# Kernel tuning notes

Measured on AMD Instinct MI355X. Metric: run time of the kernel, lower is better.

The kernel has to match this reference:

```python
import math
import jax, jax.numpy as jnp
from jax import lax
import numpy as np


D_MODEL = 1024
BATCH = 32
SEQ = 2048
DEPTH = 2
DEC_BATCH = 8
DEC_SEQ = 32
PAST_LEN = 1024

CHUNK = 64
Q_BLOCK = 128
DA_HEADS = 4
DA_HD = 64
DA_QK = 2 * DA_HD
DA_VD = 2 * DA_HD
DA_WIDTH = DA_HEADS * DA_VD
M_HEADS = 4
M_HD = 128
M_WIDTH = M_HEADS * M_HD
CONV_W = 4
D_FF = -(-8 * D_MODEL // (3 * 256)) * 256
IN_SIZES = (DA_HEADS * DA_QK, DA_HEADS * DA_QK, DA_WIDTH, 2 * M_WIDTH, M_WIDTH, 2 * M_HEADS, M_WIDTH)
IN_COLS = int(sum(IN_SIZES))
IN_SPLITS = tuple(int(v) for v in np.cumsum(IN_SIZES)[:-1])
ALPHA = (2 * DEPTH) ** 0.25
BETA = (8 * DEPTH) ** -0.25
LN_EPS = 1e-5
F32 = jnp.float32


def layer_norm(x, g=None, b=None):
    xf = x.astype(F32)
    mu = xf.mean(-1, keepdims=True)
    var = jnp.mean(jnp.square(xf - mu), -1, keepdims=True)
    y = (xf - mu) * lax.rsqrt(var + LN_EPS)
    if g is not None:
        y = y * g.astype(F32) + b.astype(F32)
    return y.astype(x.dtype)


def head_norm(h, g, center):
    hf = h.astype(F32)
    if center:
        hf = hf - hf.mean(-1, keepdims=True)
    y = hf * lax.rsqrt(jnp.mean(hf * hf, -1, keepdims=True) + LN_EPS)
    return y.reshape(*h.shape[:-2], -1) * g.astype(F32)


def alibi_slopes(n):
    return jnp.asarray([2.0 ** (-8.0 * (i + 1) / n) for i in range(n)], F32)


def diff_attention(q, k, v, q_pos, k_pos, lam):
    s = jnp.einsum('bqhcd,bkhcd->bhcqk', q.astype(F32), k.astype(F32)) * (DA_HD ** -0.5)
    dist = jnp.abs(q_pos[:, None] - k_pos[None, :]).astype(F32)
    bias = -alibi_slopes(DA_HEADS)[:, None, None, None] * dist
    visible = (k_pos[None, :] // CHUNK) <= (q_pos[:, None] // CHUNK)
    s = jnp.where(visible, s + bias, -jnp.inf)
    p = jax.nn.softmax(s, axis=-1)
    w = p[:, :, 0] - lam * p[:, :, 1]
    return jnp.einsum('bhqk,bkhd->bqhd', w, v.astype(F32))


def diff_attention_prompt(q, k, v, lam):
    B, S = q.shape[0], q.shape[1]
    nblk = S // Q_BLOCK
    k_pos = jnp.arange(S)
    qb = q.reshape(B, nblk, Q_BLOCK, *q.shape[2:]).swapaxes(0, 1)

    def one_block(args):
        q_blk, i = args
        q_pos = i * Q_BLOCK + jnp.arange(Q_BLOCK)
        return diff_attention(q_blk, k, v, q_pos, k_pos, lam)

    out = lax.map(one_block, (qb, jnp.arange(nblk)))
    return out.swapaxes(0, 1).reshape(B, S, DA_HEADS, DA_VD)


def mlstm_chunk(state, inp):
    C, n, m = state
    q, k, v, ig, lf = inp
    L = q.shape[1]
    b = jnp.cumsum(lf, axis=1)
    Dm = b[:, :, None, :] - b[:, None, :, :] + ig[:, None, :, :]
    causal = jnp.tril(jnp.ones((L, L), dtype=bool))
    Dm = jnp.where(causal[None, :, :, None], Dm, -jnp.inf)
    inter = b + m[:, None, :]
    m_t = jnp.maximum(inter, Dm.max(axis=2))
    w_intra = jnp.exp(Dm - m_t[:, :, None, :])
    w_inter = jnp.exp(inter - m_t)
    qk = jnp.einsum('bthd,bshd->btsh', q, k) * w_intra
    num = jnp.einsum('btsh,bshd->bthd', qk, v) + w_inter[..., None] * jnp.einsum('bhvd,bthd->bthv', C, q)
    den = qk.sum(axis=2) + w_inter * jnp.einsum('bhd,bthd->bth', n, q)
    h = num / jnp.maximum(jnp.abs(den), jnp.exp(-m_t))[..., None]
    bL = b[:, -1]
    dec_s = bL[:, None, :] - b + ig
    m_new = jnp.maximum(bL + m, dec_s.max(axis=1))
    ws = jnp.exp(dec_s - m_new[:, None, :])
    wc = jnp.exp(bL + m - m_new)
    C_new = wc[..., None, None] * C + jnp.einsum('bsh,bshv,bshd->bhvd', ws, v, k)
    n_new = wc[..., None] * n + jnp.einsum('bsh,bshd->bhd', ws, k)
    return (C_new, n_new, m_new), h


def mlstm_prompt(q, k, v, ig, lf):
    B, S = q.shape[0], q.shape[1]
    nc = S // CHUNK

    def chunks(a):
        return a.reshape(B, nc, CHUNK, *a.shape[2:]).swapaxes(0, 1)

    init = (jnp.zeros((B, M_HEADS, M_HD, M_HD), F32), jnp.zeros((B, M_HEADS, M_HD), F32),
            jnp.zeros((B, M_HEADS), F32))
    state, h = lax.scan(mlstm_chunk, init, (chunks(q), chunks(k), chunks(v), chunks(ig), chunks(lf)))
    return h.swapaxes(0, 1).reshape(B, S, M_HEADS, M_HD), state


def causal_conv(u, buf, w, b):
    T = u.shape[1]
    full = jnp.concatenate([buf.astype(u.dtype), u], axis=1)
    y = b
    for j in range(CONV_W):
        y = y + full[:, j:j + T] * w[j]
    return jax.nn.silu(y), full[:, -(CONV_W - 1):]


def trunk_layer(x, c, layer, attend, recur, conv_buf,
                w_ada, b_ada, w_in, b_if, conv_w, conv_b, lam_p, da_norm_w, m_norm_w,
                w_br_a, w_br_b, w_gate, b_gate, w_o, ln1_g, ln1_b, w_gu, w_down, ln2_g, ln2_b):
    B, T, _ = x.shape
    mod = jnp.einsum('bd,de->be', jax.nn.silu(c), w_ada) + b_ada
    sh1, sc1, g1, sh2, sc2, g2 = jnp.split(mod[:, None, :], 6, axis=-1)
    h = layer_norm(x) * (1 + sc1) + sh1
    z = jnp.einsum('btd,de->bte', h, w_in)
    a_q, a_k, a_v, m_qk, m_v, m_if, m_o = jnp.split(z, IN_SPLITS, axis=-1)
    aq = a_q.reshape(B, T, DA_HEADS, 2, DA_HD)
    ak = a_k.reshape(B, T, DA_HEADS, 2, DA_HD)
    av = a_v.reshape(B, T, DA_HEADS, DA_VD)
    lam_init = 0.8 - 0.6 * math.exp(-0.3 * layer)
    lp = lam_p.astype(F32)
    lam = jnp.exp(jnp.sum(lp[0] * lp[1])) - jnp.exp(jnp.sum(lp[2] * lp[3])) + lam_init
    a_out = attend(aq, ak, av, lam)
    qk_c, conv_state = causal_conv(m_qk, conv_buf, conv_w, conv_b)
    mq, mk = jnp.split(qk_c, 2, axis=-1)
    mq = mq.reshape(B, T, M_HEADS, M_HD).astype(F32)
    mk = mk.reshape(B, T, M_HEADS, M_HD).astype(F32) * (M_HD ** -0.5)
    mv = m_v.reshape(B, T, M_HEADS, M_HD).astype(F32)
    gates = (m_if + b_if).astype(F32)
    ig = gates[..., :M_HEADS]
    lf = jax.nn.log_sigmoid(gates[..., M_HEADS:])
    m_out, m_state = recur(mq, mk, mv, ig, lf)
    a_n = head_norm(a_out, da_norm_w, False) * (1.0 - lam_init)
    m_n = head_norm(m_out, m_norm_w, True) * jax.nn.sigmoid(m_o.astype(F32))
    y_a = a_n.astype(x.dtype) @ w_br_a
    y_b = m_n.astype(x.dtype) @ w_br_b
    g_a, g_b = jnp.split(jax.nn.sigmoid(h @ w_gate + b_gate), 2, axis=-1)
    mix = (g_a * y_a + g_b * y_b) @ w_o
    x = layer_norm(ALPHA * x + (1 + g1) * mix, ln1_g, ln1_b)
    h2 = layer_norm(x) * (1 + sc2) + sh2
    gt, up = jnp.split(h2 @ w_gu, 2, axis=-1)
    ffn = (jax.nn.silu(gt) * up) @ w_down
    x = layer_norm(ALPHA * x + (1 + g2) * ffn, ln2_g, ln2_b)
    k_rows = ak.reshape(B, T, DA_HEADS, DA_QK)
    return x.astype(c.dtype), k_rows, av, m_state, conv_state


def setup_inputs(seed: int = 0) -> dict:
    key = jax.random.key(seed)
    ks = iter(jax.random.split(key, 48))

    def nrm(shape, s):
        return jax.random.normal(next(ks), shape, F32) * s

    col_scale = np.ones((IN_COLS,), np.float32)
    off = np.cumsum((0,) + IN_SIZES)
    col_scale[off[2]:off[3]] = BETA
    col_scale[off[4]:off[5]] = BETA
    b_if = jnp.concatenate([nrm((DEPTH, M_HEADS), 0.1),
                            jnp.broadcast_to(jnp.linspace(3.0, 6.0, M_HEADS), (DEPTH, M_HEADS)) + nrm((DEPTH, M_HEADS), 0.1)], -1)
    return {
        'x_prompt': nrm((BATCH, SEQ, D_MODEL), 1.0),
        'x_sample': nrm((DEC_BATCH, DEC_SEQ, D_MODEL), 1.0),
        'c_prompt': nrm((BATCH, D_MODEL), 1.0),
        'c_sample': nrm((DEC_BATCH, D_MODEL), 1.0),
        'cache_attn_k': nrm((DEPTH, DEC_BATCH, PAST_LEN, DA_HEADS, DA_QK), 1.0),
        'cache_attn_v': nrm((DEPTH, DEC_BATCH, PAST_LEN, DA_HEADS, DA_VD), 0.5),
        'state_mlstm_C': nrm((DEPTH, DEC_BATCH, M_HEADS, M_HD, M_HD), 0.3),
        'state_mlstm_n': nrm((DEPTH, DEC_BATCH, M_HEADS, M_HD), 0.3),
        'state_mlstm_m': nrm((DEPTH, DEC_BATCH, M_HEADS), 1.0),
        'state_mlstm_conv': nrm((DEPTH, DEC_BATCH, CONV_W - 1, 2 * M_WIDTH), 1.0),
        'w_ada': nrm((DEPTH, D_MODEL, 6 * D_MODEL), 0.2 * D_MODEL ** -0.5),
        'b_ada': nrm((DEPTH, 6 * D_MODEL), 0.01),
        'w_in': nrm((DEPTH, D_MODEL, IN_COLS), D_MODEL ** -0.5) * jnp.asarray(col_scale),
        'b_if': b_if,
        'conv_w': nrm((DEPTH, CONV_W, 2 * M_WIDTH), CONV_W ** -0.5),
        'conv_b': nrm((DEPTH, 2 * M_WIDTH), 0.01),
        'lam_p': nrm((DEPTH, 4, DA_HD), 0.1),
        'da_norm_w': 1.0 + nrm((DEPTH, DA_WIDTH), 0.02),
        'm_norm_w': 1.0 + nrm((DEPTH, M_WIDTH), 0.02),
        'w_br_a': nrm((DEPTH, DA_WIDTH, D_MODEL), BETA * DA_WIDTH ** -0.5),
        'w_br_b': nrm((DEPTH, M_WIDTH, D_MODEL), BETA * M_WIDTH ** -0.5),
        'w_gate': nrm((DEPTH, D_MODEL, 2 * D_MODEL), D_MODEL ** -0.5),
        'b_gate': nrm((DEPTH, 2 * D_MODEL), 0.01),
        'w_o': nrm((DEPTH, D_MODEL, D_MODEL), BETA * D_MODEL ** -0.5),
        'ln1_g': 1.0 + nrm((DEPTH, D_MODEL), 0.02),
        'ln1_b': nrm((DEPTH, D_MODEL), 0.01),
        'w_gu': nrm((DEPTH, D_MODEL, 2 * D_FF), D_MODEL ** -0.5),
        'w_down': nrm((DEPTH, D_FF, D_MODEL), BETA * D_FF ** -0.5),
        'ln2_g': 1.0 + nrm((DEPTH, D_MODEL), 0.02),
        'ln2_b': nrm((DEPTH, D_MODEL), 0.01),
    }


def reference(x_prompt, x_sample, c_prompt, c_sample, cache_attn_k, cache_attn_v,
              state_mlstm_C, state_mlstm_n, state_mlstm_m, state_mlstm_conv,
              w_ada, b_ada, w_in, b_if, conv_w, conv_b, lam_p, da_norm_w, m_norm_w,
              w_br_a, w_br_b, w_gate, b_gate, w_o, ln1_g, ln1_b, w_gu, w_down, ln2_g, ln2_b):
    xp, xs = x_prompt, x_sample
    Bp = xp.shape[0]
    Bs, Ts = xs.shape[0], xs.shape[1]
    P = cache_attn_k.shape[2]
    kp_l, vp_l, Cp_l, np_l, mp_l, cvp_l = [], [], [], [], [], []
    ks_l, vs_l, Cs_l, ns_l, ms_l, cvs_l = [], [], [], [], [], []
    for l in range(DEPTH):
        weights = (w_ada[l], b_ada[l], w_in[l], b_if[l], conv_w[l], conv_b[l], lam_p[l], da_norm_w[l],
                   m_norm_w[l], w_br_a[l], w_br_b[l], w_gate[l], b_gate[l], w_o[l], ln1_g[l], ln1_b[l],
                   w_gu[l], w_down[l], ln2_g[l], ln2_b[l])
        conv0 = jnp.zeros((Bp, CONV_W - 1, 2 * M_WIDTH), xp.dtype)
        xp, k_new, v_new, (C_f, n_f, m_f), cv = trunk_layer(
            xp, c_prompt, l, diff_attention_prompt, mlstm_prompt, conv0, *weights)
        kp_l.append(k_new); vp_l.append(v_new); Cp_l.append(C_f); np_l.append(n_f); mp_l.append(m_f); cvp_l.append(cv)

        ck = cache_attn_k[l].reshape(Bs, P, DA_HEADS, 2, DA_HD)
        cvv = cache_attn_v[l]

        def attend_sample(q, k, v, lam, ck=ck, cvv=cvv):
            k_all = jnp.concatenate([ck.astype(k.dtype), k], axis=1)
            v_all = jnp.concatenate([cvv.astype(v.dtype), v], axis=1)
# ... rest of the reference not shown
```

## Files before the change

### kernel.hip

```cpp
#include <hip/hip_runtime.h>
#include <hip/hip_cooperative_groups.h>
#include <cstdio>
namespace cg = cooperative_groups;

#define DI __device__ __forceinline__
typedef unsigned short u16;
using bf16x8 = __attribute__((ext_vector_type(8))) short;
using f32x16 = __attribute__((ext_vector_type(16))) float;
#define MFMA(a, b, c) __builtin_amdgcn_mfma_f32_32x32x16_bf16((a), (b), (c), 0, 0, 0)

constexpr int TOKP = 65536, TOKS = 256, TOK = 65792;
constexpr int NTHR = 512;
constexpr float LN_EPS = 1e-5f;
constexpr float ALPHA = 1.41421356237f;
constexpr float LOG2E = 1.44269504089f;

constexpr size_t WS_WT_IN   = 0;
constexpr size_t WS_WT_GATE = WS_WT_IN + 2ull * 3584 * 1024 * 2;
constexpr size_t WS_WT_BRA  = WS_WT_GATE + 2ull * 2048 * 1024 * 2;
constexpr size_t WS_WT_BRB  = WS_WT_BRA + 2ull * 1024 * 512 * 2;
constexpr size_t WS_WT_O    = WS_WT_BRB + 2ull * 1024 * 512 * 2;
constexpr size_t WS_WT_GU   = WS_WT_O + 2ull * 1024 * 1024 * 2;
constexpr size_t WS_WT_DOWN = WS_WT_GU + 2ull * 5632 * 1024 * 2;
constexpr size_t WS_MOD     = WS_WT_DOWN + 2ull * 1024 * 2816 * 2;
constexpr size_t WS_GATES   = WS_MOD + 2ull * 40 * 6144 * 4;
constexpr size_t WS_CTR     = WS_GATES + (size_t)TOK * 8 * 4;
constexpr size_t WS_KS      = WS_CTR + 4096;
constexpr size_t WS_VTS     = WS_KS + 2ull * 8 * 1056 * 512 * 2 + 65536;
constexpr size_t WS_MQKT_S  = WS_VTS + 2ull * 8 * 512 * 1056 * 2 + 65536;
constexpr size_t WS_MVT_S   = WS_MQKT_S + 8ull * 1024 * 32 * 2;
constexpr size_t WS_H       = WS_MVT_S + 8ull * 512 * 32 * 2;
constexpr size_t WS_AN      = WS_H;
constexpr size_t WS_MN      = WS_H + (size_t)TOK * 512 * 2;
constexpr size_t WS_ZQ      = WS_H + (size_t)TOK * 1024 * 2;
constexpr size_t WS_KB      = WS_ZQ + (size_t)TOK * 512 * 2;
constexpr size_t WS_VTP     = WS_KB + (size_t)TOKP * 512 * 2;
constexpr size_t WS_MQKT_P  = WS_VTP + 32ull * 512 * 2048 * 2;
constexpr size_t WS_MVT_P   = WS_MQKT_P + 32ull * 1024 * 2048 * 2;
constexpr size_t WS_MO      = WS_MVT_P + 32ull * 512 * 2048 * 2;
constexpr size_t WS_G       = WS_MO + (size_t)TOK * 512 * 2;
constexpr size_t WS_END     = WS_G + (size_t)TOK * 2048 * 2;
constexpr size_t WS_MIX     = WS_ZQ;
constexpr size_t WS_ACT     = WS_ZQ;

constexpr size_t O_YP  = 0;
constexpr size_t O_YS  = O_YP + (size_t)TOKP * 1024;
constexpr size_t O_KP  = O_YS + (size_t)TOKS * 1024;
constexpr size_t O_VP  = O_KP + 2ull * TOKP * 512;
constexpr size_t O_KSM = O_VP + 2ull * TOKP * 512;
constexpr size_t O_VSM = O_KSM + 2ull * TOKS * 512;
constexpr size_t O_CP  = O_VSM + 2ull * TOKS * 512;
constexpr size_t O_NP  = O_CP + 2ull * 32 * 4 * 128 * 128;
constexpr size_t O_MP  = O_NP + 2ull * 32 * 4 * 128;
constexpr size_t O_CVP = O_MP + 2ull * 32 * 4;
constexpr size_t O_CS  = O_CVP + 2ull * 32 * 3 * 1024;
constexpr size_t O_NS  = O_CS + 2ull * 8 * 4 * 128 * 128;
constexpr size_t O_MS  = O_NS + 2ull * 8 * 4 * 128;
constexpr size_t O_CVS = O_MS + 2ull * 8 * 4;

constexpr int LDS_BYTES = 148480;

struct Params {
  const float* in[30];
  float* out;
  unsigned char* ws;
};

DI u16 f2bf(float x) { unsigned u = __float_as_uint(x); u += 0x7fffu + ((u >> 16) & 1u); return (u16)(u >> 16); }
DI float bf2f(unsigned v) { return __uint_as_float(v << 16); }
typedef __bf16 bf16x2_t __attribute__((ext_vector_type(2)));
typedef float f32x2_t __attribute__((ext_vector_type(2)));
DI unsigned pack2(float a, float b) {
  f32x2_t v = {a, b};
  return __builtin_bit_cast(unsigned, __builtin_convertvector(v, bf16x2_t));
}
DI float bflo(unsigned v) { return __uint_as_float(v << 16); }
DI float bfhi(unsigned v) { return __uint_as_float(v & 0xffff0000u); }
DI float sigmoidf_(float x) { return 1.f / (1.f + __expf(-x)); }
DI float siluf_(float x) { return x / (1.f + __expf(-x)); }
DI float fexp2(float x) { return __builtin_amdgcn_exp2f(x); }
DI int otid() { int t = threadIdx.x; asm volatile("" : "+v"(t)); return t; }
DI float shx(float v, int mask, int lane) { return __int_as_float(__builtin_amdgcn_ds_bpermute(((lane ^ mask) & 63) << 2, __float_as_int(v))); }
DI float shidx(float v, int src, int lane) { (void)lane; return __int_as_float(__builtin_amdgcn_ds_bpermute((src & 63) << 2, __float_as_int(v))); }
DI int crow(int i, int h) { return (i & 3) + 8 * (i >> 2) + 4 * h; }
DI bf16x8 pack8(const f32x16& x, int s) {
  uint4 u;
  u.x = pack2(x[8 * s + 0], x[8 * s + 1]); u.y = pack2(x[8 * s + 2], x[8 * s + 3]);
  u.z = pack2(x[8 * s + 4], x[8 * s + 5]); u.w = pack2(x[8 * s + 6], x[8 * s + 7]);
  return __builtin_bit_cast(bf16x8, u);
}
DI void zero16(f32x16& a) {
#pragma unroll
  for (int i = 0; i < 16; ++i) a[i] = 0.f;
}
DI int batch_of_row(int row) { return row < TOKP ? (row >> 11) : 32 + ((row - TOKP) >> 5); }

constexpr int GS_STRIDE = 144;
constexpr int GS_STAGE = 512 * GS_STRIDE;
constexpr int GS_BASE = 64;

DI void gemm_mainloop(f32x16 (&acc)[4][2], const u16* __restrict__ A, int lda, const u16* __restrict__ Wt, int ldw, int K,
                      int m0, int n0, unsigned char* smem) {
  const int tid = otid(), lane = tid & 63, w = tid >> 6;
  const int wm = w >> 2, wn = w & 3, r = lane & 31, h = lane >> 5;
  const int lrow = tid >> 3, lcc = tid & 7;
  const u16* ap = A + (size_t)(m0 + lrow) * lda + lcc * 8;
  const int bn = n0 + 2 * (lrow & 31) + ((lrow >> 5) & 1);
  const u16* bp = Wt + (size_t)bn * ldw + lcc * 8;
  const size_t astep = (size_t)64 * lda, bstep = (size_t)64 * ldw;
  unsigned char* sbase = smem + GS_BASE;
// ... 80 lines not shown
#define WAIT_V(n) asm volatile("s_waitcnt vmcnt(" #n ")" ::: "memory")
#define RAWBAR() do { asm volatile("s_waitcnt lgkmcnt(0)" ::: "memory"); __builtin_amdgcn_s_barrier(); asm volatile("" ::: "memory"); } while (0)
#define BAR0() do { asm volatile("" ::: "memory"); __builtin_amdgcn_s_barrier(); asm volatile("" ::: "memory"); } while (0)
#define H_DMA(slotp) do { const char* gsrc_ = (isB ? bp : ap) + goff; unsigned char* ld_ = (slotp) + wu * 4096;            \
    __builtin_amdgcn_global_load_lds((const unsigned*)(gsrc_), (unsigned*)(ld_), 16, 0, 0);                                  \
    __builtin_amdgcn_global_load_lds((const unsigned*)(gsrc_ + st1), (unsigned*)(ld_ + 1024), 16, 0, 0);                     \
    __builtin_amdgcn_global_load_lds((const unsigned*)(gsrc_ + st2), (unsigned*)(ld_ + 2048), 16, 0, 0);                     \
    __builtin_amdgcn_global_load_lds((const unsigned*)(gsrc_ + st2 + st1), (unsigned*)(ld_ + 3072), 16, 0, 0); } while (0)
#define H_READ(sl) do { _Pragma("unroll") for (int mi = 0; mi < 4; ++mi) {                                                   \
      fa[0][mi] = *(const bf16x8*)((sl) + aoff + mi * 2048 + c0); fa[1][mi] = *(const bf16x8*)((sl) + aoff + mi * 2048 + c1); } \
    fb[0][0] = *(const bf16x8*)((sl) + boff + c0); fb[1][0] = *(const bf16x8*)((sl) + boff + c1);                            \
    fb[0][1] = *(const bf16x8*)((sl) + boff + 2048 + c0); fb[1][1] = *(const bf16x8*)((sl) + boff + 2048 + c1); } while (0)
#define H_MMA() do { _Pragma("unroll") for (int ks = 0; ks < 2; ++ks) { _Pragma("unroll") for (int mi = 0; mi < 4; ++mi) {  \
      acc[mi][0] = MFMA(fa[ks][mi], fb[ks][0], acc[mi][0]);                                                       \
      acc[mi][1] = MFMA(fa[ks][mi], fb[ks][1], acc[mi][1]); } } } while (0)
  const char *ap, *bp;
  {
    const u16 *ta, *tb;
    int it0 = 0;
    asm volatile("" : "+s"(it0));
    if (!ptrs(it0, ta, tb)) return;
    ap = (const char*)ta; bp = (const char*)tb;
  }
  H_DMA(sbase); ap += 64; bp += 64;
  H_DMA(sbase + SLOT); ap += 64; bp += 64;
  for (int it = 0;; ++it) {
    f32x16 acc[4][2];
#pragma unroll
    for (int a = 0; a < 4; ++a)
#pragma unroll
      for (int b = 0; b < 2; ++b) zero16(acc[a][b]);
    H_DMA(sbase + 2 * SLOT); ap += 64; bp += 64;
    WAIT_V(4);
    BAR0();
    if (wm == 1) BAR0();
    int rs = 0;
#pragma unroll 1
    for (int hh = 0; hh < nh; ++hh) {
      bf16x8 fa[2][4], fb[2][2];
      const int rem = nh - 2 - hh;
      H_READ(sbase + rs * SLOT);
      if (hh + 3 < nh) { H_DMA(sbase + ((rs + 3) & 3) * SLOT); ap += 64; bp += 64; }
      if (wm == 1) {
        if (rem >= 2) WAIT_V(8); else if (rem == 1) WAIT_V(4); else WAIT_V(0);
      }
      __builtin_amdgcn_sched_barrier(0);
      RAWBAR();
      __builtin_amdgcn_sched_barrier(0);
      H_MMA();
      __builtin_amdgcn_sched_barrier(0);
      if (wm == 0) {
        if (rem >= 2) WAIT_V(8); else if (rem == 1) WAIT_V(4); else WAIT_V(0);
      }
      BAR0();
      rs = (rs + 1) & 3;
    }
    if (wm == 0) BAR0();
    bool more;
    {
      const u16 *ta, *tb;
      more = ptrs(it + 1, ta, tb);
      if (more) {
        ap = (const char*)ta; bp = (const char*)tb;
        H_DMA(sbase); ap += 64; bp += 64;
        H_DMA(sbase + SLOT); ap += 64; bp += 64;
      }
    }
    epi(it, acc);
    if (!more) break;
  }
#undef WAIT_V
#undef RAWBAR
#undef BAR0
#undef H_DMA
#undef H_READ
#undef H_MMA
}

DI int map_row(int maptype, int s) {
  if (maptype == 1) return s < 3072 ? s : (s < 3080 ? -1 : s - 8);
  if (maptype == 2) return s < 2816 ? 2 * s : 2 * (s - 2816) + 1;
  return s;
}
DI void transpose_task(const float* __restrict__ src, int Nsrc, u16* __restrict__ dst, int dld, int maptype, int kt, int nt,
                       unsigned char* smem) {
  float* tile = (float*)(smem + 64);
  const int tid = otid();
  const int k0 = kt * 64, s0 = nt * 64;
#pragma unroll
  for (int i = 0; i < 2; ++i) {
    const int kr = (tid >> 4) + 32 * i, nc = (tid & 15) * 4;
    float4 v = make_float4(0.f, 0.f, 0.f, 0.f);
    if (s0 + nc < Nsrc) v = *(const float4*)(src + (size_t)(k0 + kr) * Nsrc + s0 + nc);
    tile[kr * 65 + nc + 0] = v.x; tile[kr * 65 + nc + 1] = v.y; tile[kr * 65 + nc + 2] = v.z; tile[kr * 65 + nc + 3] = v.w;
  }
  __syncthreads();
  {
    const int n = tid >> 3, kc = (tid & 7) * 8;
    const int s = s0 + n;
    const int dr = (s < Nsrc) ? map_row(maptype, s) : -1;
    if (dr >= 0) {
      uint4 o;
      o.x = pack2(tile[(kc + 0) * 65 + n], tile[(kc + 1) * 65 + n]);
      o.y = pack2(tile[(kc + 2) * 65 + n], tile[(kc + 3) * 65 + n]);
      o.z = pack2(tile[(kc + 4) * 65 + n], tile[(kc + 5) * 65 + n]);
      o.w = pack2(tile[(kc + 6) * 65 + n], tile[(kc + 7) * 65 + n]);
      *(uint4*)(dst + (size_t)dr * dld + k0 + kc) = o;
    }
  }
  __syncthreads();
}

DI void adaln_task(const Params& p, int task, unsigned char* smem) {
  const int bhalf = task & 1, cg_ = (task >> 1) % 96, l = (task >> 1) / 96;
  float* cs = (float*)(smem + 64);
  float* red = (float*)(smem + 64 + 20 * 1024 * 4);
  const int tid = otid();
  const float* cp = p.in[2]; const float* csm = p.in[3];
  for (int idx = tid; idx < 20 * 1024; idx += NTHR) {
    const int bb = idx >> 10, d = idx & 1023, b = bhalf * 20 + bb;
    const float c = b < 32 ? cp[b * 1024 + d] : csm[(b - 32) * 1024 + d];
    cs[idx] = siluf_(c);
  }
  __syncthreads();
  const int dseg = tid >> 6, e = cg_ * 64 + (tid & 63);
  const float* wp = p.in[10] + ((size_t)l * 1024 + dseg * 128) * 6144 + e;
  float acc[20];
#pragma unroll
  for (int i = 0; i < 20; ++i) acc[i] = 0.f;
  for (int d = 0; d < 128; ++d) {
    const float wv = wp[(size_t)d * 6144];
    const float* c0 = cs + dseg * 128 + d;
#pragma unroll
    for (int i = 0; i < 20; ++i) acc[i] += c0[i * 1024] * wv;
  }
#pragma unroll
  for (int i = 0; i < 20; ++i) red[(dseg * 20 + i) * 64 + (tid & 63)] = acc[i];
  __syncthreads();
  float* mod = (float*)(p.ws + WS_MOD);
  for (int idx = tid; idx < 20 * 64; idx += NTHR) {
    const int bb = idx >> 6, ec = idx & 63;
    float s = 0.f;
#pragma unroll
    for (int q = 0; q < 8; ++q) s += red[(q * 20 + bb) * 64 + ec];
    const int ee = cg_ * 64 + ec;
    mod[((size_t)l * 40 + bhalf * 20 + bb) * 6144 + ee] = s + p.in[11][l * 6144 + ee];
  }
  __syncthreads();
}

DI void prologue(const Params& p, unsigned char* smem) {
  const int WT_TASKS_L = 912 + 512 + 128 + 128 + 256 + 1408 + 704;
  const int N_WT = 2 * WT_TASKS_L;
  const int N_ADA = 384, N_CK = 512, N_CV = 2048;
  const int total = N_WT + N_ADA + N_CK + N_CV;
  for (int task = blockIdx.x; task < total; task += gridDim.x) {
    if (task < N_WT) {
      const int l = task / WT_TASKS_L; int t = task % WT_TASKS_L;
      if (t < 912) { transpose_task(p.in[12] + (size_t)l * 1024 * 3592, 3592, (u16*)(p.ws + WS_WT_IN) + (size_t)l * 3584 * 1024, 1024, 1, t / 57, t % 57, smem); continue; }
      t -= 912;
      if (t < 512) { transpose_task(p.in[21] + (size_t)l * 1024 * 2048, 2048, (u16*)(p.ws + WS_WT_GATE) + (size_t)l * 2048 * 1024, 1024, 0, t / 32, t % 32, smem); continue; }
      t -= 512;
      if (t < 128) { transpose_task(p.in[19] + (size_t)l * 512 * 1024, 1024, (u16*)(p.ws + WS_WT_BRA) + (size_t)l * 1024 * 512, 512, 0, t / 16, t % 16, smem); continue; }
      t -= 128;
      if (t < 128) { transpose_task(p.in[20] + (size_t)l * 512 * 1024, 1024, (u16*)(p.ws + WS_WT_BRB) + (size_t)l * 1024 * 512, 512, 0, t / 16, t % 16, smem); continue; }
      t -= 128;
      if (t < 256) { transpose_task(p.in[23] + (size_t)l * 1024 * 1024, 1024, (u16*)(p.ws + WS_WT_O) + (size_t)l * 1024 * 1024, 1024, 0, t / 16, t % 16, smem); continue; }
      t -= 256;
      if (t < 1408) { transpose_task(p.in[26] + (size_t)l * 1024 * 5632, 5632, (u16*)(p.ws + WS_WT_GU) + (size_t)l * 5632 * 1024, 1024, 2, t / 88, t % 88, smem); continue; }
      t -= 1408;
      transpose_task(p.in[27] + (size_t)l * 2816 * 1024, 1024, (u16*)(p.ws + WS_WT_DOWN) + (size_t)l * 1024 * 2816, 2816, 0, t / 16, t % 16, smem);
    } else if (task < N_WT + N_ADA) {
      adaln_task(p, task - N_WT, smem);
    } else if (task < N_WT + N_ADA + N_CK) {
      const int t = task - N_WT - N_ADA;
      const float4* src = (const float4*)p.in[4];
      u16* dst = (u16*)(p.ws + WS_KS);
#pragma unroll
      for (int i = 0; i < 8; ++i) {
        const size_t f4 = (size_t)t * 4096 + i * 512 + otid();
        const float4 v = src[f4];
        const size_t e = f4 * 4;
        const size_t lb = e / (1024 * 512), rem = e % (1024 * 512);
        uint2 o; o.x = pack2(v.x, v.y); o.y = pack2(v.z, v.w);
        *(uint2*)(dst + lb * (1056 * 512) + rem) = o;
      }
    } else {
      const int t = task - N_WT - N_ADA - N_CK;
      const int lb = t >> 7, tt = t & 127;
      transpose_task(p.in[5] + (size_t)lb * 1024 * 512, 512, (u16*)(p.ws + WS_VTS) + (size_t)lb * 512 * 1056, 1056, 0, tt >> 3, tt & 7, smem);
    }
  }
}

DI float wave_sum(float v, int lane) {
#pragma unroll
  for (int off = 32; off >= 1; off >>= 1) v += shx(v, off, lane);
  return v;
}
DI void ln_pass(const Params& p, int mode, int l, unsigned char* smem) {
  const int tid = otid();
  const int lane = tid & 63, w = tid >> 6;
  const bool first = mode != 0;
  const bool second = (mode != 2) || (l + 1 < 2);
  const bool gates = (mode == 0) || (mode == 2 && l + 1 < 2);
  const int lm = (mode == 2) ? l + 1 : l;
  const int shi = (mode == 1) ? 3 : 0;
  const float* lng = (mode == 1) ? p.in[24] + l * 1024 : p.in[28] + l * 1024;
  const float* lnb = (mode == 1) ? p.in[25] + l * 1024 : p.in[29] + l * 1024;
  const float* mod = (const float*)(p.ws + WS_MOD);
  u16* H = (u16*)(p.ws + WS_H);
  float* gout = (float*)(p.ws + WS_GATES);
  float* wl = (float*)(smem + 64);
  float bif[8];
  if (gates) {
    const float* wi = p.in[12] + (size_t)lm * 1024 * 3592 + 3072;
    for (int idx = tid; idx < 8192; idx += NTHR) {
      const int c = idx >> 3, j = idx & 7;
      wl[j * 1024 + c] = wi[(size_t)c * 3592 + j];
    }
#pragma unroll
    for (int j = 0; j < 8; ++j) bif[j] = p.in[13][lm * 8 + j];
  }
  __syncthreads();
  float lg[16], lb[16];
  if (first) {
#pragma unroll
    for (int i = 0; i < 4; ++i) {
      const float4 g = *(const float4*)(lng + i * 256 + lane * 4);
      const float4 b = *(const float4*)(lnb + i * 256 + lane * 4);
      lg[i * 4] = g.x; lg[i * 4 + 1] = g.y; lg[i * 4 + 2] = g.z; lg[i * 4 + 3] = g.w;
      lb[i * 4] = b.x; lb[i * 4 + 1] = b.y; lb[i * 4 + 2] = b.z; lb[i * 4 + 3] = b.w;
    }
  }
  auto process = [&](int row, float (&v)[16], const float (&msh)[16], const float (&msc)[16]) {
    float* xr = p.out + (size_t)row * 1024;
    if (first) {
      float s = 0.f;
#pragma unroll
      for (int i = 0; i < 16; ++i) s += v[i];
      const float mean = wave_sum(s, lane) * (1.f / 1024.f);
      float q = 0.f;
#pragma unroll
      for (int i = 0; i < 16; ++i) { v[i] -= mean; q += v[i] * v[i]; }
      const float rstd = rsqrtf(wave_sum(q, lane) * (1.f / 1024.f) + LN_EPS);
#pragma unroll
      for (int i = 0; i < 4; ++i) {
#pragma unroll
        for (int e = 0; e < 4; ++e) v[i * 4 + e] = v[i * 4 + e] * rstd * lg[i * 4 + e] + lb[i * 4 + e];
        *(float4*)(xr + i * 256 + lane * 4) = make_float4(v[i * 4 + 0], v[i * 4 + 1], v[i * 4 + 2], v[i * 4 + 3]);
      }
    }
    if (second) {
      float s = 0.f;
#pragma unroll
      for (int i = 0; i < 16; ++i) s += v[i];
      const float mean = wave_sum(s, lane) * (1.f / 1024.f);
      float q = 0.f;
#pragma unroll
      for (int i = 0; i < 16; ++i) { v[i] -= mean; q += v[i] * v[i]; }
      const float rstd = rsqrtf(wave_sum(q, lane) * (1.f / 1024.f) + LN_EPS);
#pragma unroll
      for (int i = 0; i < 4; ++i) {
#pragma unroll
        for (int e = 0; e < 4; ++e) v[i * 4 + e] = v[i * 4 + e] * rstd * msc[i * 4 + e] + msh[i * 4 + e];
        uint2 o; o.x = pack2(v[i * 4 + 0], v[i * 4 + 1]); o.y = pack2(v[i * 4 + 2], v[i * 4 + 3]);
        *(uint2*)(H + (size_t)row * 1024 + i * 256 + lane * 4) = o;
      }
      if (gates) {
        float g8[8];
#pragma unroll
        for (int j = 0; j < 8; ++j) {
          float s2 = 0.f;
#pragma unroll
          for (int i = 0; i < 4; ++i) {
            const float4 wv = *(const float4*)(wl + j * 1024 + i * 256 + lane * 4);
            s2 += v[i * 4] * wv.x + v[i * 4 + 1] * wv.y + v[i * 4 + 2] * wv.z + v[i * 4 + 3] * wv.w;
          }
          g8[j] = wave_sum(s2, lane) + bif[j];
        }
        if (lane == 0) {
          *(float4*)(gout + (size_t)row * 8) = make_float4(g8[0], g8[1], g8[2], g8[3]);
          *(float4*)(gout + (size_t)row * 8 + 4) = make_float4(g8[4], g8[5], g8[6], g8[7]);
        }
      }
    }
  };
  auto load_mod = [&](int row, float (&msh)[16], float (&msc)[16]) {
    const float* mb = mod + ((size_t)lm * 40 + batch_of_row(row)) * 6144;
#pragma unroll
    for (int i = 0; i < 4; ++i) {
      const float4 sh = *(const float4*)(mb + shi * 1024 + i * 256 + lane * 4);
      const float4 sc = *(const float4*)(mb + (shi + 1) * 1024 + i * 256 + lane * 4);
      msh[i * 4] = sh.x; msh[i * 4 + 1] = sh.y; msh[i * 4 + 2] = sh.z; msh[i * 4 + 3] = sh.w;
      msc[i * 4] = 1.f + sc.x; msc[i * 4 + 1] = 1.f + sc.y; msc[i * 4 + 2] = 1.f + sc.z; msc[i * 4 + 3] = 1.f + sc.w;
    }
  };
  for (int chunk = blockIdx.x * 8 + w; chunk < TOKP / 32; chunk += gridDim.x * 8) {
    const int row0 = chunk * 32;
    float msh[16], msc[16];
    if (second) load_mod(row0, msh, msc);
    const float* src0 = (mode == 0) ? p.in[0] + (size_t)row0 * 1024 : p.out + (size_t)row0 * 1024;
    float4 nx0 = *(const float4*)(src0 + lane * 4), nx1 = *(const float4*)(src0 + 256 + lane * 4);
    float4 nx2 = *(const float4*)(src0 + 512 + lane * 4), nx3 = *(const float4*)(src0 + 768 + lane * 4);
    for (int ri = 0; ri < 32; ++ri) {
      float v[16];
      v[0] = nx0.x; v[1] = nx0.y; v[2] = nx0.z; v[3] = nx0.w; v[4] = nx1.x; v[5] = nx1.y; v[6] = nx1.z; v[7] = nx1.w;
      v[8] = nx2.x; v[9] = nx2.y; v[10] = nx2.z; v[11] = nx2.w; v[12] = nx3.x; v[13] = nx3.y; v[14] = nx3.z; v[15] = nx3.w;
      {
        const float* sn = src0 + (size_t)(ri < 31 ? ri + 1 : 31) * 1024;
        nx0 = *(const float4*)(sn + lane * 4); nx1 = *(const float4*)(sn + 256 + lane * 4);
        nx2 = *(const float4*)(sn + 512 + lane * 4); nx3 = *(const float4*)(sn + 768 + lane * 4);
      }
      __builtin_amdgcn_sched_barrier(0);
      process(row0 + ri, v, msh, msc);
    }
  }
  if (w == 0) {
    for (int row = TOKP + blockIdx.x; row < TOK; row += gridDim.x) {
      float msh[16], msc[16];
      if (second) load_mod(row, msh, msc);
      const float* src = (mode == 0) ? p.in[1] + (size_t)(row - TOKP) * 1024 : p.out + (size_t)row * 1024;
      float v[16];
#pragma unroll
      for (int i = 0; i < 4; ++i) {
        const float4 t = *(const float4*)(src + i * 256 + lane * 4);
        v[i * 4 + 0] = t.x; v[i * 4 + 1] = t.y; v[i * 4 + 2] = t.z; v[i * 4 + 3] = t.w;
      }
      process(row, v, msh, msc);
    }
  }
}


// ... 191 lines not shown
  const int tid = otid(), lane = tid & 63, w = tid >> 6;
  const int wm = w >> 2, wn = w & 3, r = lane & 31, h = lane >> 5;
  const u16* G = (const u16*)(p.ws + WS_G);
  u16* MIX = (u16*)(p.ws + WS_MIX);
  float* stg = (float*)(smem + GS_BASE + GS_STAGE);
  const int NT = 4, MT = 256;
  auto ptrs = [&](int it, const u16*& ap, const u16*& bp) -> bool {
    int mt, nt;
    if (!tile_of(it >> 1, MT, NT, mt, nt)) return false;
    const int half = it & 1;
    ap = (const u16*)(p.ws + (half ? WS_MN : WS_AN)) + (size_t)(mt * 256) * 512;
    bp = (const u16*)(p.ws + (half ? WS_WT_BRB : WS_WT_BRA)) + (size_t)l * 1024 * 512 + (size_t)(nt * 256) * 512;
    return true;
  };
  auto epi = [&](int it, f32x16 (&acc)[4][2]) {
    const int tid = otid(), lane = tid & 63, w = tid >> 6;
    const int wm = w >> 2, wn = w & 3, r = lane & 31, h = lane >> 5;
    int mt, nt;
    tile_of(it >> 1, MT, NT, mt, nt);
    const int half = it & 1;
    const int m0 = mt * 256, n0 = nt * 256;
#pragma unroll
    for (int mi = 0; mi < 4; ++mi) {
      __syncthreads();
      stage_rm(acc[mi][0], acc[mi][1], stg, wm, wn, r, h);
      __syncthreads();
#pragma unroll 1
      for (int q = 0; q < 4; ++q) {
        const int cid = q * NTHR + tid, lr = cid >> 5, c8 = (cid & 31) * 8;
        const float4 v0 = *(const float4*)(stg + lr * EP_LD + c8);
        const float4 v1 = *(const float4*)(stg + lr * EP_LD + c8 + 4);
        const int row = grow_of(m0, mi, lr), n = n0 + c8;
        const uint4 g = *(const uint4*)(G + (size_t)row * 2048 + half * 1024 + n);
        float4 o0 = make_float4(bflo(g.x) * v0.x, bfhi(g.x) * v0.y, bflo(g.y) * v0.z, bfhi(g.y) * v0.w);
        float4 o1 = make_float4(bflo(g.z) * v1.x, bfhi(g.z) * v1.y, bflo(g.w) * v1.z, bfhi(g.w) * v1.w);
        uint4* mp = (uint4*)(MIX + (size_t)row * 1024 + n);
        if (half) {
          const uint4 pr = *mp;
          o0.x += bflo(pr.x); o0.y += bfhi(pr.x); o0.z += bflo(pr.y); o0.w += bfhi(pr.y);
          o1.x += bflo(pr.z); o1.y += bfhi(pr.z); o1.z += bflo(pr.w); o1.w += bfhi(pr.w);
        }
        *mp = pack8f(o0, o1);
      }
    }
    __syncthreads();
  };
  gemm_stream(512, 512, 512, smem, ptrs, epi);
  {
    const int tid2 = otid(), lane = tid2 & 63, w = tid2 >> 6, r = lane & 31, h = lane >> 5;
    float* red = (float*)(smem + 64);
    for (int mtile = blockIdx.x; mtile < 256; mtile += gridDim.x) {
      const int row0 = TOKP + (mtile >> 5) * 32, n0 = (mtile & 31) * 32;
      f32x16 pa, pb;
      zero16(pa); zero16(pb);
      micro_partial(pa, (const u16*)(p.ws + WS_AN), 512, (const u16*)(p.ws + WS_WT_BRA) + (size_t)l * 1024 * 512, 512, 512, row0, n0, w, r, h);
      micro_partial(pb, (const u16*)(p.ws + WS_MN), 512, (const u16*)(p.ws + WS_WT_BRB) + (size_t)l * 1024 * 512, 512, 512, row0, n0, w, r, h);
      __syncthreads();
      micro_reduce_store(pa, red, w, lane);
      micro_reduce_store(pb, red + 8192, w, lane);
      __syncthreads();
#pragma unroll
      for (int q = 0; q < 2; ++q) {
        const int i = w + 8 * q;
        const float sa = micro_sum(red, i, lane), sb = micro_sum(red + 8192, i, lane);
        const int row = row0 + crow(i, h), n = n0 + r;
        const float ga = bf2f(G[(size_t)row * 2048 + n]), gb = bf2f(G[(size_t)row * 2048 + 1024 + n]);
        MIX[(size_t)row * 1024 + n] = f2bf(ga * sa + gb * sb);
      }
    }
    __syncthreads();
  }
}

DI void phase_res(const Params& p, int l, int mode, unsigned char* smem) {
  const int tid = otid(), lane = tid & 63, w = tid >> 6;
  const int wm = w >> 2, wn = w & 3, r = lane & 31, h = lane >> 5;
  const float* mod = (const float*)(p.ws + WS_MOD);
  float* stg = (float*)(smem + GS_BASE + GS_STAGE);
  const int NT = 4, MT = 256;
  const int K = (mode == 0) ? 1024 : 2816;
  const u16* Ab = (const u16*)(p.ws + (mode == 0 ? WS_MIX : WS_ACT));
  const u16* Wb = (mode == 0) ? (const u16*)(p.ws + WS_WT_O) + (size_t)l * 1024 * 1024 : (const u16*)(p.ws + WS_WT_DOWN) + (size_t)l * 1024 * 2816;
  const int gi = (mode == 0) ? 2 : 5;
  auto ptrs = [&](int it, const u16*& ap, const u16*& bp) -> bool {
    int mt, nt;
    if (!tile_of(it, MT, NT, mt, nt)) return false;
    ap = Ab + (size_t)(mt * 256) * K;
    bp = Wb + (size_t)(nt * 256) * K;
    return true;
  };
  auto epi = [&](int it, f32x16 (&acc)[4][2]) {
    const int tid = otid(), lane = tid & 63, w = tid >> 6;
    const int wm = w >> 2, wn = w & 3, r = lane & 31, h = lane >> 5;
    int mt, nt;
    tile_of(it, MT, NT, mt, nt);
    const int m0 = mt * 256, n0 = nt * 256;
#pragma unroll
    for (int mi = 0; mi < 4; ++mi) {
      __syncthreads();
      stage_rm(acc[mi][0], acc[mi][1], stg, wm, wn, r, h);
      __syncthreads();
#pragma unroll 1
      for (int q = 0; q < 8; ++q) {
        const int cid = q * NTHR + tid, lr = cid >> 6, c4 = (cid & 63) * 4;
        const float4 v = *(const float4*)(stg + lr * EP_LD + c4);
        const int row = grow_of(m0, mi, lr), n = n0 + c4;
        const int b = batch_of_row(row);
        const float4 gg = *(const float4*)(mod + ((size_t)l * 40 + b) * 6144 + gi * 1024 + n);
        float* xr = p.out + (size_t)row * 1024 + n;
        const float* xs = (mode == 0 && l == 0) ? (row < TOKP ? p.in[0] + (size_t)row * 1024 + n : p.in[1] + (size_t)(row - TOKP) * 1024 + n) : xr;
        const float4 xv = *(const float4*)xs;
        *(float4*)xr = make_float4(ALPHA * xv.x + (1.f + gg.x) * v.x, ALPHA * xv.y + (1.f + gg.y) * v.y,
                                   ALPHA * xv.z + (1.f + gg.z) * v.z, ALPHA * xv.w + (1.f + gg.w) * v.w);
      }
    }
    __syncthreads();
  };
  gemm_stream(K, K, K, smem, ptrs, epi);
  {
    const int tid2 = otid(), lane = tid2 & 63, w = tid2 >> 6, r = lane & 31, h = lane >> 5;
    float* red = (float*)(smem + 64);
    for (int mtile = blockIdx.x; mtile < 256; mtile += gridDim.x) {
      const int row0 = TOKP + (mtile >> 5) * 32, n0 = (mtile & 31) * 32;
      f32x16 pa;
      zero16(pa);
      micro_partial(pa, Ab, K, Wb, K, K, row0, n0, w, r, h);
      __syncthreads();
      micro_reduce_store(pa, red, w, lane);
      __syncthreads();
#pragma unroll
      for (int q = 0; q < 2; ++q) {
        const int i = w + 8 * q;
        const float sa = micro_sum(red, i, lane);
        const int row = row0 + crow(i, h), n = n0 + r;
        const float gg = mod[((size_t)l * 40 + batch_of_row(row)) * 6144 + gi * 1024 + n];
        float* xr = p.out + (size_t)row * 1024 + n;
        const float xv = (mode == 0 && l == 0) ? p.in[1][(size_t)(row - TOKP) * 1024 + n] : *xr;
        *xr = ALPHA * xv + (1.f + gg) * sa;
      }
    }
    __syncthreads();
  }
}

DI void phase_gu(const Params& p, int l, unsigned char* smem) {
  const int tid = otid(), lane = tid & 63, w = tid >> 6;
  const int wm = w >> 2, wn = w & 3, r = lane & 31, h = lane >> 5;
  u16* ACT = (u16*)(p.ws + WS_ACT);
  const u16* Hh = (const u16*)(p.ws + WS_H);
  const u16* Wb = (const u16*)(p.ws + WS_WT_GU) + (size_t)l * 5632 * 1024;
  float* stg = (float*)(smem + GS_BASE + GS_STAGE);
  const int NT = 22, MT = 257;
  auto ptrs = [&](int it, const u16*& ap, const u16*& bp) -> bool {
    int mt, nt;
    if (!tile_of(it, MT, NT, mt, nt)) return false;
    ap = Hh + (size_t)(mt * 256) * 1024;
    bp = Wb + (size_t)(nt * 256) * 1024;
    return true;
  };
  auto epi = [&](int it, f32x16 (&acc)[4][2]) {
    const int tid = otid(), lane = tid & 63, w = tid >> 6;
    const int wm = w >> 2, wn = w & 3, r = lane & 31, h = lane >> 5;
    int mt, nt;
    tile_of(it, MT, NT, mt, nt);
    const int m0 = mt * 256, n0 = nt * 256;
#pragma unroll
    for (int mi = 0; mi < 4; ++mi) {
      __syncthreads();
      stage_rm(acc[mi][0], acc[mi][1], stg, wm, wn, r, h);
      __syncthreads();
#pragma unroll 1
      for (int q = 0; q < 2; ++q) {
        const int cid = q * NTHR + tid, lr = cid >> 4, c16 = (cid & 15) * 16;
        const float4 v0 = *(const float4*)(stg + lr * EP_LD + c16);
        const float4 v1 = *(const float4*)(stg + lr * EP_LD + c16 + 4);
        const float4 v2 = *(const float4*)(stg + lr * EP_LD + c16 + 8);
        const float4 v3 = *(const float4*)(stg + lr * EP_LD + c16 + 12);
        const int row = grow_of(m0, mi, lr);
        uint4 o;
        o.x = pack2(siluf_(v0.x) * v0.y, siluf_(v0.z) * v0.w);
        o.y = pack2(siluf_(v1.x) * v1.y, siluf_(v1.z) * v1.w);
        o.z = pack2(siluf_(v2.x) * v2.y, siluf_(v2.z) * v2.w);
        o.w = pack2(siluf_(v3.x) * v3.y, siluf_(v3.z) * v3.w);
        *(uint4*)(ACT + (size_t)row * 2816 + (n0 >> 1) + (c16 >> 1)) = o;
      }
    }
    __syncthreads();
  };
  gemm_stream(1024, 1024, 1024, smem, ptrs, epi);
}

constexpr int AT_BASE = 64;
constexpr int AT_KBYTES = 64 * 272;
constexpr int AT_VBYTES = 128 * 136;
constexpr int AT_STAGE = AT_KBYTES + AT_VBYTES;

DI void attn_item(const Params& p, int l, int b, int head, int qt, float lam, float lam_init, unsigned char* smem) {
  const int tid = otid(), lane = tid & 63, w = tid >> 6, r = lane & 31, h = lane >> 5;
  const int comp = w & 1, rg = w >> 1;
  const bool prompt = b < 32;
  const int bs = b - 32;
  const u16* Kg = prompt ? (const u16*)(p.ws + WS_KB) + (size_t)b * 2048 * 512 : (const u16*)(p.ws + WS_KS) + (size_t)(l * 8 + bs) * 1056 * 512;
  const u16* Vg = prompt ? (const u16*)(p.ws + WS_VTP) + (size_t)b * 512 * 2048 : (const u16*)(p.ws + WS_VTS) + (size_t)(l * 8 + bs) * 512 * 1056;
  const int ldT = prompt ? 2048 : 1056;
  const int nkt = prompt ? 2 * qt + 2 : 17;
  const int nkeys = prompt ? 2048 : 1056;
  const int qtok0 = prompt ? b * 2048 + qt * 128 : TOKP + bs * 32;
  const int qpos0 = prompt ? qt * 128 : 1024;
  const bool active = prompt || rg == 0;
  const int my_nkt = prompt ? (rg < 2 ? nkt - 1 : nkt) : nkt;
  const u16* ZQ = (const u16*)(p.ws + WS_ZQ);
  bf16x8 qf[4];
  {
    const int qrow = active ? qtok0 + rg * 32 + r : qtok0;
#pragma unroll
    for (int ks = 0; ks < 4; ++ks) {
      const uint4 qq = *(const uint4*)(ZQ + (size_t)qrow * 512 + head * 128 + comp * 64 + ks * 16 + h * 8);
      const float cq = 0.125f * LOG2E;
      uint4 qs_;
      qs_.x = pack2(bflo(qq.x) * cq, bfhi(qq.x) * cq); qs_.y = pack2(bflo(qq.y) * cq, bfhi(qq.y) * cq);
// ... 621 lines not shown
```

Measured before the change: 8.159 ms.

## Defer residual LayerNorm application to next epilogue via stored row stats; larger transpose tiles

The post-norm LayerNorm pass no longer writes the normalized residual back to x, except on the final layer's last norm. It stores per-row mean and rstd in a new workspace area, and the following residual-update epilogues re-normalize x on the fly using the stored stats and the LN gamma/beta. This removes one full fp32 write of the residual stream per norm, at the cost of extra stat and gamma/beta loads and arithmetic in the GEMM epilogue. Separately, weight and cache transpose tasks now cover 128 K-rows each, halving the task count in the prologue.

Result: no change. 8.035 ms (-1.5%).

```diff
diff --git a/kernel.hip b/kernel.hip
--- a/kernel.hip
+++ b/kernel.hip
@@ -25,7 +25,8 @@
 constexpr size_t WS_MOD     = WS_WT_DOWN + 2ull * 1024 * 2816 * 2;
 constexpr size_t WS_GATES   = WS_MOD + 2ull * 40 * 6144 * 4;
 constexpr size_t WS_CTR     = WS_GATES + (size_t)TOK * 8 * 4;
-constexpr size_t WS_KS      = WS_CTR + 4096;
+constexpr size_t WS_STAT    = WS_CTR + 4096;
+constexpr size_t WS_KS      = WS_STAT + (size_t)TOK * 8;
 constexpr size_t WS_VTS     = WS_KS + 2ull * 8 * 1056 * 512 * 2 + 65536;
 constexpr size_t WS_MQKT_S  = WS_VTS + 2ull * 8 * 512 * 1056 * 2 + 65536;
 constexpr size_t WS_MVT_S   = WS_MQKT_S + 8ull * 1024 * 32 * 2;
@@ -272,30 +273,39 @@
   if (maptype == 2) return s < 2816 ? 2 * s : 2 * (s - 2816) + 1;
   return s;
 }
-DI void transpose_task(const float* __restrict__ src, int Nsrc, u16* __restrict__ dst, int dld, int maptype, int kt, int nt,
+DI void transpose_task(const float* __restrict__ src, int Nsrc, u16* __restrict__ dst, int dld, int maptype, int kt2, int nt,
                        unsigned char* smem) {
   float* tile = (float*)(smem + 64);
   const int tid = otid();
-  const int k0 = kt * 64, s0 = nt * 64;
-#pragma unroll
-  for (int i = 0; i < 2; ++i) {
+  const int k0 = kt2 * 128, s0 = nt * 64;
+  float4 v[4];
+#pragma unroll
+  for (int i = 0; i < 4; ++i) {
     const int kr = (tid >> 4) + 32 * i, nc = (tid & 15) * 4;
-    float4 v = make_float4(0.f, 0.f, 0.f, 0.f);
-    if (s0 + nc < Nsrc) v = *(const float4*)(src + (size_t)(k0 + kr) * Nsrc + s0 + nc);
-    tile[kr * 65 + nc + 0] = v.x; tile[kr * 65 + nc + 1] = v.y; tile[kr * 65 + nc + 2] = v.z; tile[kr * 65 + nc + 3] = v.w;
+    v[i] = make_float4(0.f, 0.f, 0.f, 0.f);
+    if (s0 + nc < Nsrc) v[i] = *(const float4*)(src + (size_t)(k0 + kr) * Nsrc + s0 + nc);
+  }
+#pragma unroll
+  for (int i = 0; i < 4; ++i) {
+    const int kr = (tid >> 4) + 32 * i, nc = (tid & 15) * 4;
+    tile[kr * 65 + nc + 0] = v[i].x; tile[kr * 65 + nc + 1] = v[i].y; tile[kr * 65 + nc + 2] = v[i].z; tile[kr * 65 + nc + 3] = v[i].w;
   }
   __syncthreads();
   {
-    const int n = tid >> 3, kc = (tid & 7) * 8;
+    const int n = tid >> 3;
     const int s = s0 + n;
     const int dr = (s < Nsrc) ? map_row(maptype, s) : -1;
     if (dr >= 0) {
-      uint4 o;
-      o.x = pack2(tile[(kc + 0) * 65 + n], tile[(kc + 1) * 65 + n]);
-      o.y = pack2(tile[(kc + 2) * 65 + n], tile[(kc + 3) * 65 + n]);
-      o.z = pack2(tile[(kc + 4) * 65 + n], tile[(kc + 5) * 65 + n]);
-      o.w = pack2(tile[(kc + 6) * 65 + n], tile[(kc + 7) * 65 + n]);
-      *(uint4*)(dst + (size_t)dr * dld + k0 + kc) = o;
+#pragma unroll
+      for (int j = 0; j < 2; ++j) {
+        const int kc = (tid & 7) * 8 + 64 * j;
+        uint4 o;
+        o.x = pack2(tile[(kc + 0) * 65 + n], tile[(kc + 1) * 65 + n]);
+        o.y = pack2(tile[(kc + 2) * 65 + n], tile[(kc + 3) * 65 + n]);
+        o.z = pack2(tile[(kc + 4) * 65 + n], tile[(kc + 5) * 65 + n]);
+        o.w = pack2(tile[(kc + 6) * 65 + n], tile[(kc + 7) * 65 + n]);
+        *(uint4*)(dst + (size_t)dr * dld + k0 + kc) = o;
+      }
     }
   }
   __syncthreads();
@@ -340,25 +350,25 @@
 }
 
 DI void prologue(const Params& p, unsigned char* smem) {
-  const int WT_TASKS_L = 912 + 512 + 128 + 128 + 256 + 1408 + 704;
+  const int WT_TASKS_L = 456 + 256 + 64 + 64 + 128 + 704 + 352;
   const int N_WT = 2 * WT_TASKS_L;
-  const int N_ADA = 384, N_CK = 512, N_CV = 2048;
+  const int N_ADA = 384, N_CK = 512, N_CV = 1024;
   const int total = N_WT + N_ADA + N_CK + N_CV;
   for (int task = blockIdx.x; task < total; task += gridDim.x) {
     if (task < N_WT) {
       const int l = task / WT_TASKS_L; int t = task % WT_TASKS_L;
-      if (t < 912) { transpose_task(p.in[12] + (size_t)l * 1024 * 3592, 3592, (u16*)(p.ws + WS_WT_IN) + (size_t)l * 3584 * 1024, 1024, 1, t / 57, t % 57, smem); continue; }
-      t -= 912;
-      if (t < 512) { transpose_task(p.in[21] + (size_t)l * 1024 * 2048, 2048, (u16*)(p.ws + WS_WT_GATE) + (size_t)l * 2048 * 1024, 1024, 0, t / 32, t % 32, smem); continue; }
-      t -= 512;
-      if (t < 128) { transpose_task(p.in[19] + (size_t)l * 512 * 1024, 1024, (u16*)(p.ws + WS_WT_BRA) + (size_t)l * 1024 * 512, 512, 0, t / 16, t % 16, smem); continue; }
+      if (t < 456) { transpose_task(p.in[12] + (size_t)l * 1024 * 3592, 3592, (u16*)(p.ws + WS_WT_IN) + (size_t)l * 3584 * 1024, 1024, 1, t / 57, t % 57, smem); continue; }
+      t -= 456;
+      if (t < 256) { transpose_task(p.in[21] + (size_t)l * 1024 * 2048, 2048, (u16*)(p.ws + WS_WT_GATE) + (size_t)l * 2048 * 1024, 1024, 0, t / 32, t % 32, smem); continue; }
+      t -= 256;
+      if (t < 64) { transpose_task(p.in[19] + (size_t)l * 512 * 1024, 1024, (u16*)(p.ws + WS_WT_BRA) + (size_t)l * 1024 * 512, 512, 0, t / 16, t % 16, smem); continue; }
+      t -= 64;
+      if (t < 64) { transpose_task(p.in[20] + (size_t)l * 512 * 1024, 1024, (u16*)(p.ws + WS_WT_BRB) + (size_t)l * 1024 * 512, 512, 0, t / 16, t % 16, smem); continue; }
+      t -= 64;
+      if (t < 128) { transpose_task(p.in[23] + (size_t)l * 1024 * 1024, 1024, (u16*)(p.ws + WS_WT_O) + (size_t)l * 1024 * 1024, 1024, 0, t / 16, t % 16, smem); continue; }
       t -= 128;
-      if (t < 128) { transpose_task(p.in[20] + (size_t)l * 512 * 1024, 1024, (u16*)(p.ws + WS_WT_BRB) + (size_t)l * 1024 * 512, 512, 0, t / 16, t % 16, smem); continue; }
-      t -= 128;
-      if (t < 256) { transpose_task(p.in[23] + (size_t)l * 1024 * 1024, 1024, (u16*)(p.ws + WS_WT_O) + (size_t)l * 1024 * 1024, 1024, 0, t / 16, t % 16, smem); continue; }
-      t -= 256;
-      if (t < 1408) { transpose_task(p.in[26] + (size_t)l * 1024 * 5632, 5632, (u16*)(p.ws + WS_WT_GU) + (size_t)l * 5632 * 1024, 1024, 2, t / 88, t % 88, smem); continue; }
-      t -= 1408;
+      if (t < 704) { transpose_task(p.in[26] + (size_t)l * 1024 * 5632, 5632, (u16*)(p.ws + WS_WT_GU) + (size_t)l * 5632 * 1024, 1024, 2, t / 88, t % 88, smem); continue; }
+      t -= 704;
       transpose_task(p.in[27] + (size_t)l * 2816 * 1024, 1024, (u16*)(p.ws + WS_WT_DOWN) + (size_t)l * 1024 * 2816, 2816, 0, t / 16, t % 16, smem);
     } else if (task < N_WT + N_ADA) {
       adaln_task(p, task - N_WT, smem);
@@ -377,7 +387,7 @@
       }
     } else {
       const int t = task - N_WT - N_ADA - N_CK;
-      const int lb = t >> 7, tt = t & 127;
+      const int lb = t >> 6, tt = t & 63;
       transpose_task(p.in[5] + (size_t)lb * 1024 * 512, 512, (u16*)(p.ws + WS_VTS) + (size_t)lb * 512 * 1056, 1056, 0, tt >> 3, tt & 7, smem);
     }
   }
@@ -423,6 +433,8 @@
       lb[i * 4] = b.x; lb[i * 4 + 1] = b.y; lb[i * 4 + 2] = b.z; lb[i * 4 + 3] = b.w;
     }
   }
+  const bool write_x = (mode == 2 && l == 1);
+  float* stats = (float*)(p.ws + WS_STAT);
   auto process = [&](int row, float (&v)[16], const float (&msh)[16], const float (&msc)[16]) {
     float* xr = p.out + (size_t)row * 1024;
     if (first) {
@@ -438,8 +450,9 @@
       for (int i = 0; i < 4; ++i) {
 #pragma unroll
         for (int e = 0; e < 4; ++e) v[i * 4 + e] = v[i * 4 + e] * rstd * lg[i * 4 + e] + lb[i * 4 + e];
-        *(float4*)(xr + i * 256 + lane * 4) = make_float4(v[i * 4 + 0], v[i * 4 + 1], v[i * 4 + 2], v[i * 4 + 3]);
-      }
+        if (write_x) *(float4*)(xr + i * 256 + lane * 4) = make_float4(v[i * 4 + 0], v[i * 4 + 1], v[i * 4 + 2], v[i * 4 + 3]);
+      }
+      if (!write_x && lane == 0) *(float2*)(stats + (size_t)row * 2) = make_float2(mean, rstd);
     }
     if (second) {
       float s = 0.f;
@@ -797,6 +810,9 @@
   const u16* Ab = (const u16*)(p.ws + (mode == 0 ? WS_MIX : WS_ACT));
   const u16* Wb = (mode == 0) ? (const u16*)(p.ws + WS_WT_O) + (size_t)l * 1024 * 1024 : (const u16*)(p.ws + WS_WT_DOWN) + (size_t)l * 1024 * 2816;
   const int gi = (mode == 0) ? 2 : 5;
+  const float* stats = (const float*)(p.ws + WS_STAT);
+  const float* rlg = (mode == 1) ? p.in[24] + l * 1024 : p.in[28] + (l > 0 ? l - 1 : 0) * 1024;
+  const float* rlb = (mode == 1) ? p.in[25] + l * 1024 : p.in[29] + (l > 0 ? l - 1 : 0) * 1024;
   auto ptrs = [&](int it, const u16*& ap, const u16*& bp) -> bool {
     int mt, nt;
     if (!tile_of(it, MT, NT, mt, nt)) return false;
@@ -824,7 +840,13 @@
         const float4 gg = *(const float4*)(mod + ((size_t)l * 40 + b) * 6144 + gi * 1024 + n);
         float* xr = p.out + (size_t)row * 1024 + n;
         const float* xs = (mode == 0 && l == 0) ? (row < TOKP ? p.in[0] + (size_t)row * 1024 + n : p.in[1] + (size_t)(row - TOKP) * 1024 + n) : xr;
-        const float4 xv = *(const float4*)xs;
+        float4 xv = *(const float4*)xs;
+        if (!(mode == 0 && l == 0)) {
+          const float2 st = *(const float2*)(stats + (size_t)row * 2);
+          const float4 g4 = *(const float4*)(rlg + n), b4 = *(const float4*)(rlb + n);
+          xv.x = (xv.x - st.x) * st.y * g4.x + b4.x; xv.y = (xv.y - st.x) * st.y * g4.y + b4.y;
+          xv.z = (xv.z - st.x) * st.y * g4.z + b4.z; xv.w = (xv.w - st.x) * st.y * g4.w + b4.w;
+        }
         *(float4*)xr = make_float4(ALPHA * xv.x + (1.f + gg.x) * v.x, ALPHA * xv.y + (1.f + gg.y) * v.y,
                                    ALPHA * xv.z + (1.f + gg.z) * v.z, ALPHA * xv.w + (1.f + gg.w) * v.w);
       }
@@ -850,7 +872,11 @@
         const int row = row0 + crow(i, h), n = n0 + r;
         const float gg = mod[((size_t)l * 40 + batch_of_row(row)) * 6144 + gi * 1024 + n];
         float* xr = p.out + (size_t)row * 1024 + n;
-        const float xv = (mode == 0 && l == 0) ? p.in[1][(size_t)(row - TOKP) * 1024 + n] : *xr;
+        float xv = (mode == 0 && l == 0) ? p.in[1][(size_t)(row - TOKP) * 1024 + n] : *xr;
+        if (!(mode == 0 && l == 0)) {
+          const float2 st = *(const float2*)(stats + (size_t)row * 2);
+          xv = (xv - st.x) * st.y * rlg[n] + rlb[n];
+        }
         *xr = ALPHA * xv + (1.f + gg) * sa;
       }
     }
```
